# Performance work log

Measured on AMD Instinct MI355X. Metric: run time of the kernel, lower is better.

The kernel has to match this reference:

```python
"""Hybrid decoder layer: differential attention and RG-LRU recurrence as parallel gated branches.

Post-norm DeepNorm trunk: x <- LayerNorm(alpha * x + M(x)), alpha = (2*DEPTH)^(1/4).
M(x): a single combined input projection whose columns are partitioned into
  [q | k | v | attn SiLU gate | rnn input | rnn SiLU gate | attn merge gate | rnn merge gate].
  Branch A: differential attention (8 heads, q1/q2/k1/k2 of dim 64, v of dim 128),
            partial rotary (theta 5e5) on the first 16 dims of every q/k sub-head,
            (softmax1 - lambda*softmax2) V, per-head RMSNorm * (1 - lambda_init), SiLU gate.
  Branch B: width-4 causal depthwise conv -> RG-LRU (block-diagonal r/i gates, c = 8), SiLU gate.
  Each branch is projected to D_MODEL, the two are merged with per-channel sigmoid gates
  computed from x, then one output projection.
Inputs: x (BATCH, SEQ, D_MODEL) float32 plus per-layer parameters (leading DEPTH axis).
Output: (BATCH, SEQ, D_MODEL).
"""
import math
import jax, jax.numpy as jnp
from jax import lax
import numpy as np

D_MODEL = 1024
BATCH = 8
SEQ = 4096
DEPTH = 1

ATTN_HEADS = 8
ATTN_HEAD_DIM = 64
ATTN_V_DIM = 2 * ATTN_HEAD_DIM
QK_WIDTH = ATTN_HEADS * 2 * ATTN_HEAD_DIM
ATTN_WIDTH = ATTN_HEADS * ATTN_V_DIM
ROPE_THETA = 500000.0
ROPE_DIM = ATTN_HEAD_DIM // 4
Q_BLOCK = 128
SUBLN_EPS = 1e-5
RNN_WIDTH = 1024
RNN_BLOCKS = 8
RNN_BLOCK_DIM = RNN_WIDTH // RNN_BLOCKS
CONV_WIDTH = 4
LRU_C = 8.0
LN_EPS = 1e-5

IN_WIDTHS = (QK_WIDTH, QK_WIDTH, ATTN_WIDTH, ATTN_WIDTH, RNN_WIDTH, RNN_WIDTH, D_MODEL, D_MODEL)
IN_WIDTH = sum(IN_WIDTHS)
IN_SPLITS = tuple(int(s) for s in np.cumsum(IN_WIDTHS)[:-1])


def _rope_partial(t, pos):
    inv = ROPE_THETA ** (-jnp.arange(0, ROPE_DIM, 2, dtype=jnp.float32) / ROPE_DIM)
    ang = pos.astype(jnp.float32)[:, None] * inv[None, :]
    cos = jnp.concatenate([jnp.cos(ang), jnp.cos(ang)], -1)[None, :, None, None, :]
    sin = jnp.concatenate([jnp.sin(ang), jnp.sin(ang)], -1)[None, :, None, None, :]
    tr, tp = t[..., :ROPE_DIM], t[..., ROPE_DIM:]
    half = ROPE_DIM // 2
    rot = jnp.concatenate([-tr[..., half:], tr[..., :half]], -1)
    tr = (tr.astype(jnp.float32) * cos + rot.astype(jnp.float32) * sin).astype(t.dtype)
    return jnp.concatenate([tr, tp], -1)


def _diff_attention(q, k, v, lam):
    B, S = q.shape[0], q.shape[1]
    nb = S // Q_BLOCK
    scale = ATTN_HEAD_DIM ** -0.5
    kh = jnp.transpose(k, (0, 2, 3, 1, 4))
    vh = jnp.transpose(v, (0, 2, 1, 3))
    qb = q.reshape(B, nb, Q_BLOCK, ATTN_HEADS, 2, ATTN_HEAD_DIM).transpose(1, 0, 3, 4, 2, 5)
    k_pos = jnp.arange(S)

    def block(args):
        qi, i = args
        s = jnp.einsum('bhmqd,bhmkd->bhmqk', qi, kh).astype(jnp.float32) * scale
        q_pos = i * Q_BLOCK + jnp.arange(Q_BLOCK)
        mask = k_pos[None, :] <= q_pos[:, None]
        p = jax.nn.softmax(jnp.where(mask, s, -jnp.inf), axis=-1)
        a = p[:, :, 0] - lam * p[:, :, 1]
        return jnp.einsum('bhqk,bhkv->bqhv', a.astype(vh.dtype), vh)

    out = lax.map(block, (qb, jnp.arange(nb)))
    return out.transpose(1, 0, 2, 3, 4).reshape(B, S, ATTN_HEADS, ATTN_V_DIM)


def _causal_conv(x, w, b):
    S = x.shape[1]
    xp = jnp.pad(x, ((0, 0), (CONV_WIDTH - 1, 0), (0, 0)))
    out = b
    for j in range(CONV_WIDTH):
        out = out + w[j] * xp[:, j:j + S]
    return out


def _rg_lru(x, w_a, b_a, w_x, b_x, lam_p):
    B, S, C = x.shape
    xb = x.reshape(B, S, RNN_BLOCKS, RNN_BLOCK_DIM)
    r = jax.nn.sigmoid((jnp.einsum('bsnc,ncd->bsnd', xb, w_a) + b_a).astype(jnp.float32)).reshape(B, S, C)
    i = jax.nn.sigmoid((jnp.einsum('bsnc,ncd->bsnd', xb, w_x) + b_x).astype(jnp.float32)).reshape(B, S, C)
    log_a = -LRU_C * r * jax.nn.softplus(-lam_p.astype(jnp.float32))
    a = jnp.exp(log_a)
    u = jnp.sqrt(-jnp.expm1(2.0 * log_a)) * i * x.astype(jnp.float32)

    def comb(left, right):
        a1, b1 = left
        a2, b2 = right
        return a1 * a2, a2 * b1 + b2

    _, h = lax.associative_scan(comb, (a, u), axis=1)
    return h.astype(x.dtype)


def setup_inputs(seed: int = 0) -> dict:
    key = jax.random.key(seed)
    ks = jax.random.split(key, 20)
    beta = (8.0 * DEPTH) ** -0.25
    nrm = lambda k, shape, s: jax.random.normal(k, shape, jnp.float32) * s
    x = jax.random.normal(ks[0], (BATCH, SEQ, D_MODEL), jnp.float32)
    w_in = nrm(ks[1], (DEPTH, D_MODEL, IN_WIDTH), D_MODEL ** -0.5)
    v0, v1 = IN_SPLITS[1], IN_SPLITS[2]
    w_in = w_in.at[:, :, v0:v1].multiply(beta)
    lam_q1 = nrm(ks[2], (DEPTH, ATTN_HEAD_DIM), 0.1)
    lam_k1 = nrm(ks[3], (DEPTH, ATTN_HEAD_DIM), 0.1)
    lam_q2 = nrm(ks[4], (DEPTH, ATTN_HEAD_DIM), 0.1)
    lam_k2 = nrm(ks[5], (DEPTH, ATTN_HEAD_DIM), 0.1)
    subln_g = 1.0 + nrm(ks[6], (DEPTH, ATTN_V_DIM), 0.02)
    conv_w = nrm(ks[7], (DEPTH, CONV_WIDTH, RNN_WIDTH), CONV_WIDTH ** -0.5)
    conv_b = nrm(ks[8], (DEPTH, RNN_WIDTH), 0.01)
    w_a = nrm(ks[9], (DEPTH, RNN_BLOCKS, RNN_BLOCK_DIM, RNN_BLOCK_DIM), RNN_BLOCK_DIM ** -0.5)
    b_a = nrm(ks[10], (DEPTH, RNN_BLOCKS, RNN_BLOCK_DIM), 0.01)
    w_x = nrm(ks[11], (DEPTH, RNN_BLOCKS, RNN_BLOCK_DIM, RNN_BLOCK_DIM), RNN_BLOCK_DIM ** -0.5)
    b_x = nrm(ks[12], (DEPTH, RNN_BLOCKS, RNN_BLOCK_DIM), 0.01)
    a_c = jax.random.uniform(ks[13], (DEPTH, RNN_WIDTH), jnp.float32, 0.9, 0.999)
    a0 = a_c ** (1.0 / LRU_C)
    lru_lambda = jnp.log(a0) - jnp.log1p(-a0)
    merge_b = nrm(ks[14], (DEPTH, 2 * D_MODEL), 0.01)
    w_attn_proj = nrm(ks[15], (DEPTH, ATTN_WIDTH, D_MODEL), ATTN_WIDTH ** -0.5 * beta)
    w_rnn_proj = nrm(ks[16], (DEPTH, RNN_WIDTH, D_MODEL), RNN_WIDTH ** -0.5 * beta)
    w_out = nrm(ks[17], (DEPTH, D_MODEL, D_MODEL), D_MODEL ** -0.5 * beta)
    ln_g = 1.0 + nrm(ks[18], (DEPTH, D_MODEL), 0.02)
    ln_b = nrm(ks[19], (DEPTH, D_MODEL), 0.01)
    return {"x": x, "w_in": w_in, "lam_q1": lam_q1, "lam_k1": lam_k1, "lam_q2": lam_q2,
            "lam_k2": lam_k2, "subln_g": subln_g, "conv_w": conv_w, "conv_b": conv_b,
            "w_a": w_a, "b_a": b_a, "w_x": w_x, "b_x": b_x, "lru_lambda": lru_lambda,
            "merge_b": merge_b, "w_attn_proj": w_attn_proj, "w_rnn_proj": w_rnn_proj,
            "w_out": w_out, "ln_g": ln_g, "ln_b": ln_b}


def reference(x, w_in, lam_q1, lam_k1, lam_q2, lam_k2, subln_g, conv_w, conv_b, w_a, b_a,
              w_x, b_x, lru_lambda, merge_b, w_attn_proj, w_rnn_proj, w_out, ln_g, ln_b):
    B, S, _ = x.shape
    pos = jnp.arange(S)
    alpha = (2.0 * DEPTH) ** 0.25
    for l in range(DEPTH):
        lambda_init = 0.8 - 0.6 * math.exp(-0.3 * l)
        proj = jnp.einsum('bsd,de->bse', x, w_in[l])
        q, k, v, g_att, x_rnn, g_rnn, m_att, m_rnn = jnp.split(proj, IN_SPLITS, axis=-1)

        q = _rope_partial(q.reshape(B, S, ATTN_HEADS, 2, ATTN_HEAD_DIM), pos)
        k = _rope_partial(k.reshape(B, S, ATTN_HEADS, 2, ATTN_HEAD_DIM), pos)
        v = v.reshape(B, S, ATTN_HEADS, ATTN_V_DIM)
        lam = (jnp.exp(jnp.sum(lam_q1[l].astype(jnp.float32) * lam_k1[l].astype(jnp.float32)))
               - jnp.exp(jnp.sum(lam_q2[l].astype(jnp.float32) * lam_k2[l].astype(jnp.float32)))
               + lambda_init)
        o = _diff_attention(q, k, v, lam).astype(jnp.float32)
        o = o * lax.rsqrt(jnp.mean(o * o, axis=-1, keepdims=True) + SUBLN_EPS)
        o = (o * subln_g[l].astype(jnp.float32) * (1.0 - lambda_init)).astype(x.dtype)
        o = o.reshape(B, S, ATTN_WIDTH) * jax.nn.silu(g_att)
        y_att = jnp.einsum('bse,ed->bsd', o, w_attn_proj[l])

        xc = _causal_conv(x_rnn, conv_w[l], conv_b[l])
        h = _rg_lru(xc, w_a[l], b_a[l], w_x[l], b_x[l], lru_lambda[l])
        y_rnn = jnp.einsum('bse,ed->bsd', h * jax.nn.silu(g_rnn), w_rnn_proj[l])

        gates = jax.nn.sigmoid(jnp.concatenate([m_att, m_rnn], -1) + merge_b[l])
        merged = gates[..., :D_MODEL] * y_att + gates[..., D_MODEL:] * y_rnn
        out = jnp.einsum('bsd,de->bse', merged, w_out[l])

        y = (alpha * x + out).astype(jnp.float32)
        mu = jnp.mean(y, axis=-1, keepdims=True)
        var = jnp.mean(jnp.square(y - mu), axis=-1, keepdims=True)
        y = (y - mu) * lax.rsqrt(var + LN_EPS) * ln_g[l].astype(jnp.float32) + ln_b[l].astype(jnp.float32)
        x = y.astype(x.dtype)
    return x
```

## Files before the change

kernel.hip:

```cpp
#include <hip/hip_runtime.h>
#include <cstdio>
#include <cstdint>
namespace pg8 {
#define PG8_LAS __attribute__((address_space(3)))
typedef unsigned short bf16_t;
typedef short bf16x8 __attribute__((ext_vector_type(8)));
typedef float f32x4 __attribute__((ext_vector_type(4)));
typedef unsigned u32x4 __attribute__((ext_vector_type(4)));
constexpr int BM = 256, BK = 64, HALF = 128, HTB = HALF * BK * 2  , STAGE_BYTES = 8 * HTB, NXCD = 8, WGM = 8;

__host__ __device__ __forceinline__ int lds_byte(int r, int c) { const int st = (r >> 4) * 2 + (c >> 5), rr = r & 15, cc = c & 31, ob = rr * 64 + cc * 2; return st * 1024 + (ob ^ (((ob >> 9) & 1) << 5)); }
__host__ __device__ __forceinline__ void stage_rc(int b, int& R, int& C) { const int st = b / 1024, sb = b % 1024, swz = sb ^ (((sb >> 9) & 1) << 5); R = (st >> 1) * 16 + swz / 64; C = (st & 1) * 32 + (swz % 64) / 2; }
__host__ __device__ __forceinline__ int perm32(int rho) { const int n = rho >> 4, i = rho & 15; return 8 * (i >> 2) + 4 * n + (i & 3); }

struct Unit { int pm, pn, seg; };
struct Gemm { const bf16_t* A; const bf16_t* Bt; int M, N, K; const bf16_t* A2; const bf16_t* Bt2; };

struct StaticOrder {
    int nM, nN, nwg, G, c;
    __host__ __device__ void init(int M, int N, int G_, int c_) { nM = M / BM; nN = N / BM; nwg = nM * nN; G = G_; c = c_; }
    __host__ __device__ bool next(int i, Unit& u) const {
        const long L = (long)i * G + c; if (L >= nwg) return false;
        int wgid = (int)L; { const int q = nwg / NXCD, r = nwg % NXCD, xcd = wgid % NXCD, off = wgid / NXCD; wgid = (xcd < r ? xcd * (q + 1) : r * (q + 1) + (xcd - r) * q) + off; }
        const int nig = WGM * nN, gid = wgid / nig, fm = gid * WGM, gsz = (nM - fm) < WGM ? (nM - fm) : WGM;
// ... 500 lines not shown
      #pragma unroll
      for(int i=0;i<4;++i){const int row=i*8+(lane>>3),ch=lane&7; const u32x4 v=*(const u32x4*)(stg+row*64+ch*8);
        bf16*gp=Gw+(long)row*DM+hv*64+ch*8; const u32x4 gt=*(const u32x4*)gp;
        const float4 s0=*(const float4*)(subg+hv*64+ch*8), s1=*(const float4*)(subg+hv*64+ch*8+4);
        const float sg[8]={s0.x,s0.y,s0.z,s0.w,s1.x,s1.y,s1.z,s1.w}; float rr_[8];
        #pragma unroll
        for(int e=0;e<4;++e){ const unsigned vw=v[e], gw=gt[e];
          const float v0=__uint_as_float(vw<<16), v1=__uint_as_float(vw&0xffff0000u), g0=__uint_as_float(gw<<16), g1=__uint_as_float(gw&0xffff0000u);
          rr_[2*e]=v0*sg[2*e]*0.8f*g0/(1.0f+__expf(-g0)); rr_[2*e+1]=v1*sg[2*e+1]*0.8f*g1/(1.0f+__expf(-g1)); }
        u32x4 ov; ov[0]=cvtpk_s(rr_[0],rr_[1]); ov[1]=cvtpk_s(rr_[2],rr_[3]); ov[2]=cvtpk_s(rr_[4],rr_[5]); ov[3]=cvtpk_s(rr_[6],rr_[7]);
        *(u32x4*)gp=ov; }
      asm volatile("s_waitcnt lgkmcnt(0)":::"memory");
    }
  }
  asm volatile("s_waitcnt lgkmcnt(0)\n\ts_barrier":::"memory");
  #undef DMA_K
  #undef DMA_V
  #undef CMASK
  #undef START
  #undef RESC
  #undef ROT
}
constexpr int ATTN_LDS_BYTES=LDS_BYTES;
#undef SBAR
#undef WAIT_BAR
}
#ifndef PG8_SP2
#define PG8_SP2 true
#endif
#ifndef PG8_ALIGN
#define PG8_ALIGN true
#endif
#include <hip/hip_cooperative_groups.h>
namespace cg = cooperative_groups;
#define LAS __attribute__((address_space(3)))
#define GAS __attribute__((address_space(1)))
typedef unsigned short bf16;
typedef unsigned v4u __attribute__((ext_vector_type(4)));
typedef unsigned v2u __attribute__((ext_vector_type(2)));
typedef float f32x4 __attribute__((ext_vector_type(4)));
typedef short bf16x8 __attribute__((ext_vector_type(8)));
#define LDS_WAIT() asm volatile("s_waitcnt lgkmcnt(0)" ::: "memory")
constexpr int NWAVES = 8;
constexpr int BATCH = 8, SEQ = 4096, D = 1024, M = BATCH * SEQ, NPROJ = 8192;
constexpr float LN_EPS = 1e-5f;
constexpr size_t MiB = 1u << 20;
constexpr size_t WS_WIN = 2 * MiB, WS_WAP = 18 * MiB, WS_WRP = 20 * MiB, WS_WOUT = 22 * MiB, WS_ROPE = 24 * MiB;
constexpr size_t WS_S0 = 32 * MiB, SLOT = 64 * MiB;
constexpr size_t WS_STASH = 480 * MiB, WS_END = 512 * MiB;
constexpr int RING_BYTES = 131072, LDS_BYTES = 147456;
static_assert(attn_body::LDS_BYTES <= RING_BYTES && pg8::STAGE_BYTES <= RING_BYTES, "LDS map");

__device__ __forceinline__ unsigned f2bf(float f) { unsigned u = __builtin_bit_cast(unsigned, f); return (u + 0x7fffu + ((u >> 16) & 1u)) >> 16; }
__device__ __forceinline__ unsigned pk2(float lo, float hi) { return f2bf(lo) | (f2bf(hi) << 16); }
__device__ __forceinline__ float bfu(unsigned short h) { return __builtin_bit_cast(float, (unsigned)h << 16); }
__device__ __forceinline__ float wave_sum(float v) {
#pragma unroll
    for (int o = 1; o < 64; o <<= 1) v += __shfl_xor(v, o);
    return v;
}
__device__ __forceinline__ void p0_transpose_item(const float* W, int K, int N, bf16* WT, LAS float* scr, int item, int lane) {
    const int nblk = N / 32, kb = item / nblk, nb = item % nblk, k0 = 64 * kb, n0 = 32 * nb;
#pragma unroll 8
    for (int i = 0; i < 32; ++i) { const int kk = 2 * i + (lane >> 5); scr[kk * 33 + (lane & 31)] = W[(size_t)(k0 + kk) * N + n0 + (lane & 31)]; }
    LDS_WAIT(); asm volatile("" ::: "memory");
    const int c = lane & 7;
#pragma unroll
    for (int j = 0; j < 4; ++j) { const int n = (lane >> 3) + 8 * j; const LAS float* s = scr + (8 * c) * 33 + n;
        v4u o; o.x = pk2(s[0 * 33], s[1 * 33]); o.y = pk2(s[2 * 33], s[3 * 33]); o.z = pk2(s[4 * 33], s[5 * 33]); o.w = pk2(s[6 * 33], s[7 * 33]);
        *(GAS v4u*)(WT + (size_t)(n0 + n) * K + k0 + 8 * c) = o; }
    LDS_WAIT(); asm volatile("" ::: "memory");
}

struct Args { const float* in[20]; float* out; unsigned char* ws; };
// ... 11 lines not shown
        if (r < I_SQ) { p0_transpose_item(w_rp, D, D, Wrp_t, scr, r, lane); continue; } r -= I_SQ;
        p0_transpose_item(w_out, D, D, Wout_t, scr, r, lane);
    }
    for (int m = gw; m < M; m += NGW) {
        const GAS f32x4* xr = (const GAS f32x4*)(x + (size_t)m * D) + lane;
        GAS v2u* o8 = (GAS v2u*)(XB + (size_t)m * D) + lane;
#pragma unroll
        for (int j = 0; j < 4; ++j) { const f32x4 v = xr[64 * j]; v2u w; w.x = pk2(v.x, v.y); w.y = pk2(v.z, v.w); o8[64 * j] = w; }
    }
    for (int e = gw * 64 + lane; e < SEQ * 8; e += NGW * 64) {
        const int pos = e >> 3, j = e & 7;
        const float inv = j == 0 ? 1.0f : j == 1 ? 0.1939227432012558f : j == 2 ? 0.03760603070259094f : j == 3 ? 0.007292664609849453f : j == 4 ? 0.0014142135623842478f
                        : j == 5 ? 0.00027424818836152554f : j == 6 ? 5.318296098266728e-05f : 1.0313386155758053e-05f;
        const float angf = (float)pos * inv;
        const double a = (double)angf, kk = __builtin_rint(a * 0.15915494309189535), r = a - kk * 6.283185307179586;
        const double x2 = r * r; double ts = r, tc = 1.0, sn = r, cs = 1.0;
#pragma unroll
        for (int n = 1; n <= 14; ++n) { tc *= -x2 * (1.0 / (double)((2 * n - 1) * (2 * n))); cs += tc; ts *= -x2 * (1.0 / (double)((2 * n) * (2 * n + 1))); sn += ts; }
        rope[pos * 16 + j] = (float)cs; rope[pos * 16 + 8 + j] = (float)sn;
    }
}

constexpr int RN_A = 0, RN_XCF = 34816, RN_AL = 51200, RN_UL = 68096, RN_SP = 84992, RN_SH = 87040, RN_CARRY = 89088;
__device__ __forceinline__ void rnn_unit(int b, int n, int q, const bf16* XR, bf16* GH, const float* conv_w, const float* conv_b, const float* w_a, const float* b_a, const float* w_x, const float* b_x,
                                         const float* lru_lambda, LAS unsigned char* lds) {
    int tid = threadIdx.x; asm volatile("" : "+v"(tid)); const int lane = tid & 63, wave = __builtin_amdgcn_readfirstlane(tid >> 6);
    const int d0 = q * 32, chb = n * 128;
    const int c8 = tid & 15, tg = tid >> 4;
    float cw[4][8], cb[8];
#pragma unroll
    for (int e = 0; e < 8; ++e) { cb[e] = conv_b[chb + c8 * 8 + e];
#pragma unroll
        for (int j = 0; j < 4; ++j) cw[j][e] = conv_w[j * 1024 + chb + c8 * 8 + e]; }
    const int fr = lane & 15, quad = lane >> 4;
    bf16x8 bfr[4][4];
#pragma unroll
    for (int nt = 0; nt < 4; ++nt) { const float* Wg = (nt < 2 ? w_a : w_x) + (size_t)n * 16384 + d0 + (nt & 1) * 16 + fr;
#pragma unroll
        for (int ks = 0; ks < 4; ++ks) { bf16x8 f;
#pragma unroll
            for (int j = 0; j < 8; ++j) f[j] = (short)f2bf(Wg[(size_t)(ks * 32 + quad * 8 + j) * 128]);
            bfr[nt][ks] = f; } }
    float ba[2], bx[2], sp[2];
#pragma unroll
    for (int h2 = 0; h2 < 2; ++h2) { const int ch = chb + d0 + h2 * 16 + fr; ba[h2] = b_a[ch]; bx[h2] = b_x[ch]; sp[h2] = log1pf(__expf(-lru_lambda[ch])); }
    const int dl = tid & 31, seg = tid >> 5;
    LAS unsigned char* A_l = lds + RN_A; LAS float* xcf = (LAS float*)(lds + RN_XCF); LAS float* aL = (LAS float*)(lds + RN_AL); LAS float* uL = (LAS float*)(lds + RN_UL);
// ... 7 lines not shown
        const int t0 = ck * 128;
        {
            float xr[7][8];
#pragma unroll
            for (int i = 0; i < 7; ++i) { xr[i][0] = pg8::bf_lo(raw[i].x); xr[i][1] = pg8::bf_hi(raw[i].x); xr[i][2] = pg8::bf_lo(raw[i].y); xr[i][3] = pg8::bf_hi(raw[i].y);
                                          xr[i][4] = pg8::bf_lo(raw[i].z); xr[i][5] = pg8::bf_hi(raw[i].z); xr[i][6] = pg8::bf_lo(raw[i].w); xr[i][7] = pg8::bf_hi(raw[i].w); }
#pragma unroll
            for (int tl = 0; tl < 4; ++tl) { float xc[8];
#pragma unroll
                for (int e = 0; e < 8; ++e) { float v = cb[e];
#pragma unroll
                    for (int j = 0; j < 4; ++j) v += cw[j][e] * xr[tl + j][e];
                    xc[e] = v; }
                const int t = tg * 4 + tl;
                v4u w; w.x = pk2(xc[0], xc[1]); w.y = pk2(xc[2], xc[3]); w.z = pk2(xc[4], xc[5]); w.w = pk2(xc[6], xc[7]);
                *(LAS v4u*)(A_l + t * 272 + c8 * 16) = w;
                if ((c8 >> 2) == q) { LAS f32x4* xp = (LAS f32x4*)(xcf + t * 32 + (c8 & 3) * 8); xp[0] = (f32x4){xc[0], xc[1], xc[2], xc[3]}; xp[1] = (f32x4){xc[4], xc[5], xc[6], xc[7]}; }
            }
        }
        if (ck + 1 < SEQ / 128) {
#pragma unroll
            for (int i = 0; i < 7; ++i) { const int tp = t0 + 128 + tg * 4 - 3 + i; raw[i] = *(const GAS v4u*)(XR + (rowbase + tp) * 1024 + chb + c8 * 8); }
        }
        bf16* gp = GH + (rowbase + t0 + seg * 8) * 1024 + chb + d0 + dl;
        unsigned short gv[8];
#pragma unroll
        for (int i = 0; i < 8; ++i) gv[i] = gp[(size_t)i * 1024];
        __syncthreads();
        f32x4 acc[4];
#pragma unroll
        for (int nt = 0; nt < 4; ++nt) acc[nt] = (f32x4){0.f, 0.f, 0.f, 0.f};
#pragma unroll
        for (int ks = 0; ks < 4; ++ks) { const bf16x8 af = *(const LAS bf16x8*)(A_l + (wave * 16 + fr) * 272 + ks * 64 + quad * 16);
#pragma unroll
            for (int nt = 0; nt < 4; ++nt) acc[nt] = __builtin_amdgcn_mfma_f32_16x16x32_bf16(af, bfr[nt][ks], acc[nt], 0, 0, 0); }
#pragma unroll
        for (int h2 = 0; h2 < 2; ++h2)
#pragma unroll
            for (int j = 0; j < 4; ++j) { const int t = wave * 16 + quad * 4 + j, cl = h2 * 16 + fr;
                const float r = 1.f / (1.f + __expf(-(acc[h2][j] + ba[h2]))), ig = 1.f / (1.f + __expf(-(acc[2 + h2][j] + bx[h2])));
                const float la = -8.f * r * sp[h2], av = __expf(la), y = 2.f * la;
                const float em1 = y * (1.f + y * (0.5f + y * (1.f / 6.f + y * (1.f / 24.f + y * (1.f / 120.f + y * (1.f / 720.f + y * (1.f / 5040.f)))))));
                const float uv = sqrtf(-em1) * ig * xcf[t * 32 + cl];
                aL[t * 33 + cl] = av; uL[t * 33 + cl] = uv; }
        __syncthreads();
        float as_[8], us_[8]; float P = 1.f, H = 0.f;
#pragma unroll
        for (int i = 0; i < 8; ++i) { as_[i] = aL[(seg * 8 + i) * 33 + dl]; us_[i] = uL[(seg * 8 + i) * 33 + dl]; H = as_[i] * H + us_[i]; P *= as_[i]; }
        sP[seg * 32 + dl] = P; sH[seg * 32 + dl] = H;
        __syncthreads();
        float h = carry[(ck & 1) * 32 + dl];
        for (int s = 0; s < seg; ++s) h = sP[s * 32 + dl] * h + sH[s * 32 + dl];
#pragma unroll
        for (int i = 0; i < 8; ++i) { h = as_[i] * h + us_[i]; const float g = bfu(gv[i]); gp[(size_t)i * 1024] = (bf16)f2bf(h * g / (1.f + __expf(-g))); }
        if (seg == 15) carry[((ck + 1) & 1) * 32 + dl] = h;
        __syncthreads();
    }
}

__device__ __forceinline__ void ln_row_inplace(float* row, const float* g, const float* bta, int lane) {
    GAS f32x4* xr = (GAS f32x4*)row + lane;
    f32x4 v[4]; float s = 0.f;
#pragma unroll
    for (int j = 0; j < 4; ++j) { v[j] = xr[64 * j]; s += (v[j].x + v[j].y) + (v[j].z + v[j].w); }
    const float mean = wave_sum(s) * (1.f / D); float s2 = 0.f;
#pragma unroll
    for (int j = 0; j < 4; ++j) { v[j] = v[j] - mean; s2 += (v[j].x * v[j].x + v[j].y * v[j].y) + (v[j].z * v[j].z + v[j].w * v[j].w); }
    const float rstd = 1.f / sqrtf(wave_sum(s2) * (1.f / D) + LN_EPS);
#pragma unroll
    for (int j = 0; j < 4; ++j) { const f32x4 gg = *((const GAS f32x4*)g + lane + 64 * j), bb = *((const GAS f32x4*)bta + lane + 64 * j); xr[64 * j] = v[j] * rstd * gg + bb; }
}

__global__ void __launch_bounds__(NWAVES * 64, 2) fwd_megakernel(Args args) {
    extern __shared__ __attribute__((aligned(16))) unsigned char lds[];
    cg::grid_group grid = cg::this_grid();
    LAS unsigned char* L = (LAS unsigned char*)lds;
    const int tid = threadIdx.x, lane = tid & 63, wave = __builtin_amdgcn_readfirstlane(tid >> 6);
    const int G = gridDim.x; const int bx = blockIdx.x; const int vcu = (G % 8 == 0) ? (bx % 8) * (G / 8) + bx / 8 : bx;
    unsigned char* ws = args.ws;
    const float* x = args.in[0];
    bf16* Win_t = (bf16*)(ws + WS_WIN); bf16* Wap_t = (bf16*)(ws + WS_WAP); bf16* Wrp_t = (bf16*)(ws + WS_WRP); bf16* Wout_t = (bf16*)(ws + WS_WOUT); float* rope = (float*)(ws + WS_ROPE);
    bf16* S0 = (bf16*)(ws + WS_S0);
    bf16* S1 = (bf16*)(ws + WS_S0 + 1 * SLOT);
    bf16* S2 = (bf16*)(ws + WS_S0 + 2 * SLOT);
    bf16* S3 = (bf16*)(ws + WS_S0 + 3 * SLOT);
    bf16* S4 = (bf16*)(ws + WS_S0 + 4 * SLOT);
    bf16* S5 = (bf16*)(ws + WS_S0 + 5 * SLOT);
    bf16* S6 = (bf16*)(ws + WS_S0 + 6 * SLOT);
    bf16* D0 = (bf16*)args.out;
    bf16* D1 = D0 + (size_t)M * D;
    float* stash = (float*)(ws + WS_STASH) + (size_t)bx * 32768;

    p0_prologue(x, args.in[1], args.in[15], args.in[16], args.in[17], Win_t, Wap_t, Wrp_t, Wout_t, D0, rope, L, vcu, G, wave, lane);
    grid.sync();
    {
        pg8::Gemm g{D0, Win_t, M, NPROJ, D, nullptr, nullptr}; pg8::StaticOrder S; S.init(M, NPROJ, G, bx);
        pg8::EpiProj E{S0, S1, S2, S3, S4, S5, S6, D1, rope, attn_body::C2, SEQ - 1};
        pg8::gemm_phase<pg8::EpiProj, pg8::StaticOrder, PG8_ALIGN, PG8_SP2>(L, g, S, E);
    }
    grid.sync();
#ifndef NO_RNN
    for (int u = vcu; u < 256; u += G)
        rnn_unit(u >> 5, (u >> 2) & 7, u & 3, S4, S5, args.in[7], args.in[8], args.in[9], args.in[10], args.in[11], args.in[12], args.in[13], L);
#endif
#ifndef NO_ATT
    {
        const float l1 = wave_sum(args.in[2][lane] * args.in[3][lane]), l2 = wave_sum(args.in[4][lane] * args.in[5][lane]);
        const float lam = __builtin_bit_cast(float, __builtin_amdgcn_readfirstlane(__builtin_bit_cast(int, __expf(l1) - __expf(l2) + 0.2f)));
        for (int u = vcu; u < 1024; u += G) {
            const int w = u & 255, i = u >> 8, bh = w >> 2, s = w & 3;
            const int qb = (i == 0) ? s : (i == 1) ? 7 - s : (i == 2) ? 8 + s : 15 - s;
            for (int p = 0; p < 4; ++p)
                attn_body::attn_unit<8>(bh >> 3, bh & 7, qb, p, lam, (const attn_body::bf16*)S0, (const attn_body::bf16*)S1, (const attn_body::bf16*)S2, (attn_body::bf16*)S3, args.in[6], stash, (char*)lds);
        }
    }
#endif
    grid.sync();
    {
        pg8::Gemm g{S3, Wap_t, M, D, D, S5, Wrp_t}; pg8::DualOrder S; S.init(M, D, G, bx);
        pg8::EpiMerge E{S6, D1, args.in[14], S0};
        pg8::gemm_phase<pg8::EpiMerge, pg8::DualOrder, PG8_ALIGN, PG8_SP2>(L, g, S, E);
    }
    grid.sync();
    {
        pg8::Gemm g{S0, Wout_t, M, D, D, nullptr, nullptr}; pg8::StaticOrder S; S.init(M, D, G, bx);
        pg8::EpiResF32 E{x, args.out, 1.189207115002721f};
        pg8::gemm_phase<pg8::EpiResF32, pg8::StaticOrder, PG8_ALIGN, PG8_SP2>(L, g, S, E);
    }
    grid.sync();
    { int t4 = threadIdx.x; asm volatile("" : "+v"(t4)); const int lane4 = t4 & 63, wave4 = __builtin_amdgcn_readfirstlane(t4 >> 6);
    for (int m = vcu * NWAVES + wave4; m < M; m += G * NWAVES) ln_row_inplace(args.out + (size_t)m * D, args.in[18], args.in[19], lane4); }
}

extern "C" void kernel_launch(void* const* d_in, const int* in_sizes, int n_in, void* d_out, int out_size, void* d_ws, size_t ws_size, hipStream_t stream) {
    static int grid = 0;
    if (grid == 0) {
// ... 17 lines not shown
```

Measured before the change: 1.891 ms.

## Process full 128-wide V per attention pass, halving passes from four to two

Adds new attention kernels (attn_unit3 by default, attn_unit2 as a simpler fallback) that compute P·V over the full 128-dim V in one pass per softmax branch, instead of four passes that each handle a half of V. Each branch's QK^T and softmax are therefore computed once rather than twice, which removes redundant score computation and K reloads. The cost is more accumulator registers, a larger V LDS slot, and a new hand-scheduled pipeline that interleaves MFMA, LDS reads and DMA. The RNN unit gains a separate output pointer, and probe-only macros are added.

```diff
diff --git a/kernel.hip b/kernel.hip
--- a/kernel.hip
+++ b/kernel.hip
@@ -546,6 +546,293 @@
   #undef ROT
 }
 constexpr int ATTN_LDS_BYTES=LDS_BYTES;
+constexpr int K2_SLOT=8192, V2_SLOT=16384;
+constexpr int L2_K=0, L2_V=3*K2_SLOT, L2_WS=L2_V+3*V2_SLOT, L2_OST=L2_WS+NW*64*4, LDS2_BYTES=L2_OST+NW*4096;
+__device__ __forceinline__ void attn_unit2(int b,int h,int qb,int m,float lam,const bf16*Q,const bf16*__restrict__ K,const bf16*__restrict__ V,bf16*GO,const float*__restrict__ subg,float*stash,char*shm){
+  int tid=threadIdx.x; asm volatile("":"+v"(tid)); const int lane=tid&63,r32=lane&31,hi=lane>>5; const int wid=__builtin_amdgcn_readfirstlane(tid>>6);
+  const long rowbase=(long)b*SEQ; const int q0=qb*QB;
+  const int qkcol=h*128+m*64, vcol=h*128;
+  const bf16*Qw=Q+(rowbase+q0+wid*QBLK)*DM+qkcol;
+  const bf16*Kh=K+rowbase*DM+qkcol,*Vh=V+rowbase*DM+vcol;
+  const unsigned lds0=(unsigned)(uintptr_t)shm;
+  float*wsf=(float*)(shm+L2_WS)+wid*64;
+  const bf16*ksrc=Kh+(long)lane*DM+wid*8;
+  const bf16*vsrc=Vh+(long)(16*(wid&3)+(lane>>2))*DM+(wid>>2)*32+(lane&3)*8;
+  const unsigned kdst=lds0+L2_K+wid*1024, vdst=lds0+L2_V+wid*1024;
+  #define DMA2(t,s) do{ const long go_=(long)(t)*KVBLK*DM; \
+    glds16(ksrc+go_,(unsigned)__builtin_amdgcn_readfirstlane(kdst+(s)*K2_SLOT)); \
+    glds16(vsrc+go_,(unsigned)__builtin_amdgcn_readfirstlane(vdst+(s)*V2_SLOT)); \
+    glds16(vsrc+go_+64,(unsigned)__builtin_amdgcn_readfirstlane(vdst+(s)*V2_SLOT+8192)); }while(0)
+  const int vb0=(int)(lds0+L2_V)+((lane>>4)&1)*32+(lane&3)*8+(4*hi+((lane&15)>>2))*64;
+  const char*Kbase=shm+L2_K;
+  const int NT=(q0+QB)/KVBLK;
+  asm volatile("s_waitcnt vmcnt(0)":::"memory");
+  bf16x8 qr[4];
+  #pragma unroll
+  for(int d0=0;d0<4;++d0)qr[d0]=*reinterpret_cast<const bf16x8*>(&Qw[(long)r32*DM+d0*16+hi*8]);
+  asm volatile("":"+v"(qr[0]),"+v"(qr[1]),"+v"(qr[2]),"+v"(qr[3])::"memory");
+  DMA2(0,0); DMA2(1,1);
+  float mhat=0.f,l_reg=0.f; f32x16 o[4]; o[0]=f32x16{};o[1]=f32x16{};o[2]=f32x16{};o[3]=f32x16{}; f32x16 negm=f32x16{};
+  const int qrel=wid*QBLK+r32;
+  int slot=0;
+  for(int t=0;t<NT;++t){
+    if(t+1<NT){WAIT_BAR(3);}else{WAIT_BAR(0);}
+    if(t+2<NT){ const int s2=(slot==0)?2:slot-1; DMA2(t+2,s2); }
+    f32x16 p0,p1;
+    qkt(p0,p1,Kbase+slot*K2_SLOT,qr,negm,r32,hi);
+    { const int jb=t-(NT-4); if(jb>=0)cmask(p0,p1,jb,qrel,hi); }
+    float rm=fmaxf(p0[0],p1[0]);
+    #pragma unroll
+    for(int r=1;r<16;++r){rm=fmaxf(rm,p0[r]);rm=fmaxf(rm,p1[r]);}
+    { auto rr=__builtin_amdgcn_permlane32_swap(__float_as_uint(rm),__float_as_uint(rm),false,false); rm=fmaxf(__uint_as_float(rr[0]),__uint_as_float(rr[1])); }
+    if(t==0){ mhat=rm;
+      #pragma unroll
+      for(int r=0;r<16;++r){p0[r]-=rm;p1[r]-=rm;negm[r]=-mhat;}
+    }else if(__any(rm>8.0f)){ const float dl=fmaxf(rm,0.f); mhat+=dl;
+      #pragma unroll
+      for(int r=0;r<16;++r){p0[r]-=dl;p1[r]-=dl;negm[r]=-mhat;}
+      const float f=__builtin_amdgcn_exp2f(-dl); l_reg*=f; if(hi==0)wsf[r32]=f;
+      asm volatile("s_waitcnt lgkmcnt(0)":::"memory");
+      #pragma unroll
+      for(int r=0;r<16;++r){const float fr_=wsf[crow(r,hi)]; o[0][r]*=fr_;o[1][r]*=fr_;o[2][r]*=fr_;o[3][r]*=fr_;}
+    }
+    float sacc=0.f;
+    #pragma unroll
+    for(int r=0;r<16;++r){p0[r]=__builtin_amdgcn_exp2f(p0[r]);p1[r]=__builtin_amdgcn_exp2f(p1[r]);sacc+=p0[r]+p1[r];}
+    l_reg+=sacc;
+    u32x4 pw0,pw1,pw2,pw3;
+    pw0=(u32x4){cvtpk_s(p0[0],p0[1]),cvtpk_s(p0[2],p0[3]),cvtpk_s(p0[4],p0[5]),cvtpk_s(p0[6],p0[7])};
+    pw1=(u32x4){cvtpk_s(p0[8],p0[9]),cvtpk_s(p0[10],p0[11]),cvtpk_s(p0[12],p0[13]),cvtpk_s(p0[14],p0[15])};
+    pw2=(u32x4){cvtpk_s(p1[0],p1[1]),cvtpk_s(p1[2],p1[3]),cvtpk_s(p1[4],p1[5]),cvtpk_s(p1[6],p1[7])};
+    pw3=(u32x4){cvtpk_s(p1[8],p1[9]),cvtpk_s(p1[10],p1[11]),cvtpk_s(p1[12],p1[13]),cvtpk_s(p1[14],p1[15])};
+    const int vb=vb0+slot*V2_SLOT;
+    pv(o,vb,__builtin_bit_cast(bf16x8,pw0),__builtin_bit_cast(bf16x8,pw1),__builtin_bit_cast(bf16x8,pw2),__builtin_bit_cast(bf16x8,pw3));
+    pv(o+2,vb+8192,__builtin_bit_cast(bf16x8,pw0),__builtin_bit_cast(bf16x8,pw1),__builtin_bit_cast(bf16x8,pw2),__builtin_bit_cast(bf16x8,pw3));
+    slot=(slot==2)?0:slot+1;
+  }
+  #undef DMA2
+  {auto rr=__builtin_amdgcn_permlane32_swap(__float_as_uint(l_reg),__float_as_uint(l_reg),false,false);l_reg=__uint_as_float(rr[0])+__uint_as_float(rr[1]);}
+  if(hi==0)wsf[32+r32]=l_reg;asm volatile("s_waitcnt lgkmcnt(0)":::"memory");
+  #pragma unroll
+  for(int r=0;r<16;++r){const float rl=__builtin_amdgcn_rcpf(wsf[32+crow(r,hi)]); o[0][r]*=rl;o[1][r]*=rl;o[2][r]*=rl;o[3][r]*=rl;}
+  float*st=stash+(size_t)(wid*64)*64+lane;
+  if(m==0){
+    #pragma unroll
+    for(int k=0;k<64;++k)st[k*64]=o[k>>4][k&15];
+  }else{
+    #pragma unroll
+    for(int k=0;k<64;++k)o[k>>4][k&15]=st[k*64]-lam*o[k>>4][k&15];
+    #pragma unroll
+    for(int r=0;r<16;++r){
+      float ss=o[0][r]*o[0][r]+o[1][r]*o[1][r]+o[2][r]*o[2][r]+o[3][r]*o[3][r];
+      ss+=__shfl_xor(ss,1);ss+=__shfl_xor(ss,2);ss+=__shfl_xor(ss,4);ss+=__shfl_xor(ss,8);ss+=__shfl_xor(ss,16);
+      const float rs=1.0f/sqrtf(ss*(1.0f/128.0f)+1e-5f);
+      o[0][r]*=rs;o[1][r]*=rs;o[2][r]*=rs;o[3][r]*=rs;}
+    float*stg=(float*)(shm+L2_OST)+wid*1024;
+    bf16*Gw=GO+(rowbase+q0+wid*QBLK)*DM+h*128;
+    #pragma unroll
+    for(int d0=0;d0<4;++d0){
+      #pragma unroll
+      for(int r=0;r<16;++r)stg[crow(r,hi)*32+r32]=o[d0][r];
+      asm volatile("s_waitcnt lgkmcnt(0)":::"memory");
+      #pragma unroll
+      for(int i=0;i<2;++i){const int row=i*16+(lane>>2),ch=lane&3; const float4 va=*(const float4*)(stg+row*32+ch*8), vb_=*(const float4*)(stg+row*32+ch*8+4);
+        bf16*gp=Gw+(long)row*DM+d0*32+ch*8; const u32x4 gt=*(const u32x4*)gp;
+        const float4 s0=*(const float4*)(subg+d0*32+ch*8), s1=*(const float4*)(subg+d0*32+ch*8+4);
+        const float vv[8]={va.x,va.y,va.z,va.w,vb_.x,vb_.y,vb_.z,vb_.w}; const float sg[8]={s0.x,s0.y,s0.z,s0.w,s1.x,s1.y,s1.z,s1.w}; float rr_[8];
+        #pragma unroll
+        for(int e=0;e<4;++e){ const unsigned gw=gt[e]; const float g0=__uint_as_float(gw<<16), g1=__uint_as_float(gw&0xffff0000u);
+          rr_[2*e]=vv[2*e]*sg[2*e]*0.8f*g0/(1.0f+__expf(-g0)); rr_[2*e+1]=vv[2*e+1]*sg[2*e+1]*0.8f*g1/(1.0f+__expf(-g1)); }
+        u32x4 ov; ov[0]=cvtpk_s(rr_[0],rr_[1]); ov[1]=cvtpk_s(rr_[2],rr_[3]); ov[2]=cvtpk_s(rr_[4],rr_[5]); ov[3]=cvtpk_s(rr_[6],rr_[7]);
+        *(u32x4*)gp=ov; }
+      asm volatile("s_waitcnt lgkmcnt(0)":::"memory");
+    }
+  }
+  asm volatile("s_waitcnt lgkmcnt(0)\n\ts_barrier":::"memory");
+}
+template<int THRL> __device__ __forceinline__ void attn_unit3(int b,int h,int qb,int m,float lam,const bf16*Q,const bf16*__restrict__ K,const bf16*__restrict__ V,bf16*GO,const float*__restrict__ subg,float*stash,char*shm){
+  int tid=threadIdx.x; asm volatile("":"+v"(tid)); const int lane=tid&63,r32=lane&31,hi=lane>>5; const int wid=__builtin_amdgcn_readfirstlane(tid>>6);
+  const long rowbase=(long)b*SEQ; const int q0=qb*QB;
+  const int qkcol=h*128+m*64, vcol=h*128;
+  const bf16*Qw=Q+(rowbase+q0+wid*QBLK)*DM+qkcol;
+  const bf16*Kh=K+rowbase*DM+qkcol,*Vh=V+rowbase*DM+vcol;
+  const unsigned lds0=(unsigned)(uintptr_t)shm;
+  float*wsf=(float*)(shm+L2_WS)+wid*64;
+  const bf16*ksrc=Kh+(long)lane*DM+wid*8;
+  const bf16*vsrc=Vh+(long)(16*(wid&3)+(lane>>2))*DM+(wid>>2)*32+(lane&3)*8;
+  const unsigned kdst=lds0+L2_K+wid*1024, vdst=lds0+L2_V+wid*1024;
+  #define DMA_K(t,slot) glds16(ksrc+(long)(t)*KVBLK*DM,(unsigned)__builtin_amdgcn_readfirstlane(kdst+(slot)))
+  #define DMA_V(t,slot) do{ glds16(vsrc+(long)(t)*KVBLK*DM,(unsigned)__builtin_amdgcn_readfirstlane(vdst+2*(slot))); glds16(vsrc+(long)(t)*KVBLK*DM+64,(unsigned)__builtin_amdgcn_readfirstlane(vdst+2*(slot)+8192)); }while(0)
+  const int vb0=(int)(lds0+L2_V)+((lane>>4)&1)*32+(lane&3)*8+(4*hi+((lane&15)>>2))*64;
+  const char*Kbase=shm+L2_K; bf16x8 kf[8];
+  const lds_cptr shm3=(lds_cptr)shm; const lds_cptr kp0=shm3+L2_K+hi*1024+r32*16; const lds_cptr vp0=shm3+L2_V+((lane>>4)&1)*32+(lane&3)*8+(4*hi+((lane&15)>>2))*64;
+  const int NT=(q0+QB)/KVBLK;
+  asm volatile("s_waitcnt vmcnt(0)":::"memory");
+  DMA_K(0,0);DMA_V(0,0);DMA_K(1,SLOTB);
+  bf16x8 qr[4];
+  #pragma unroll
+  for(int d0=0;d0<4;++d0)qr[d0]=*reinterpret_cast<const bf16x8*>(&Qw[(long)r32*DM+d0*16+hi*8]);
+  const lds_cptr qp=shm3+L2_OST+wid*4096+lane*16;
+  #define QLD(j) (*(const __attribute__((address_space(3))) bf16x8*)(qp+(j)*1024))
+  float mhat=0.f,l_reg=0.f;f32x16 o[4];o[0]=f32x16{};o[1]=f32x16{};o[2]=f32x16{};o[3]=f32x16{};
+  const int qrel=wid*QBLK+r32;
+  #define CMASK(P0,P1,t) do{int jb_=(t)-(NT-4); if(jb_>=0)cmask(P0,P1,jb_,qrel,hi);}while(0)
+  bool resc=false;
+  #define START(P0,P1) do{ const float rm=rowmax(P0,P1); resc=false; \
+    { const float dl=rm; mhat=fadd_s(mhat,dl); \
+      _Pragma("unroll") for(int r=0;r<16;++r){P0[r]=fsub_s(P0[r],dl);P1[r]=fsub_s(P1[r],dl);} \
+      } \
+    _Pragma("unroll") for(int r=0;r<16;++r)P0[r]=__builtin_amdgcn_exp2f(P0[r]); }while(0)
+  #define RESC() do{ if(resc){ asm volatile("s_waitcnt lgkmcnt(0)":::"memory"); \
+      _Pragma("unroll") for(int r=0;r<16;++r){const float f_=wsf[crow(r,hi)]; o[0][r]*=f_;o[1][r]*=f_;o[2][r]*=f_;o[3][r]*=f_;} } }while(0)
+  f32x16 pA0,pA1,pB0,pB1;
+  int sl_prev=0,sl_cur=0,sl_next=SLOTB;
+  #define ROT() do{sl_prev=sl_cur;sl_cur=sl_next;sl_next=(sl_next==(NSLOT-1)*SLOTB)?0:sl_next+SLOTB;}while(0)
+  DMA_K(2,2*SLOTB);
+  WAIT_BAR(4);
+  qkt(pA0,pA1,Kbase,qr,f32x16{},r32,hi);asm volatile("s_nop 15\n\ts_nop 7":"+v"(pA0),"+v"(pA1));CMASK(pA0,pA1,0);
+  START(pA0,pA1);
+  _Pragma("unroll") for(int r=0;r<16;++r)pA1[r]=__builtin_amdgcn_exp2f(pA1[r]);
+  #pragma unroll
+  for(int d0=0;d0<4;++d0)*(__attribute__((address_space(3))) bf16x8*)(qp+d0*1024)=qr[d0];
+  WAIT_BAR(0);
+  DMA_K(3,0);DMA_V(1,SLOTB);
+  ROT();
+  kload8(kf,kp0+sl_cur);
+  WAIT_BAR(3);
+  s16x4 vlo[8],vhi[8],wlo[8],whi[8]; u32x4 pw0,pw1,pw2,pw3;
+  #define PKW(P,B) cvtpk_s(P[B],P[B+1])
+  #define PAF(k) __builtin_bit_cast(bf16x8,pw##k)
+  #define VFR(i) (bf16x8){vlo[i][0],vlo[i][1],vlo[i][2],vlo[i][3],vhi[i][0],vhi[i][1],vhi[i][2],vhi[i][3]}
+  #define PIN(x) asm volatile("":"+v"(x))
+  #define MX3(a,b,c) __builtin_fmaxf(__builtin_fmaxf((a),(b)),(c))
+  #define GAPA(MF,A0,A1,A2,A3,W0,W1,PW) do{ MF; sacc+=A0; sacc+=A1; sacc+=A2; sacc+=A3; PIN(sacc); W0; W1; PIN(PW); SBAR(); }while(0)
+  #define EX(v) __builtin_amdgcn_exp2f(v)
+  #define GAPB(MF,X,B) do{ MF; X[B]=EX(X[B]); X[B+1]=EX(X[B+1]); X[B+2]=EX(X[B+2]); X[B+3]=EX(X[B+3]); PIN(X); SBAR(); }while(0)
+  #define GAPB2(MF,X,B) do{ MF; X[B]=EX(X[B]); X[B+1]=EX(X[B+1]); PIN(X); SBAR(); }while(0)
+  #define WFR(i) (bf16x8){wlo[i][0],wlo[i][1],wlo[i][2],wlo[i][3],whi[i][0],whi[i][1],whi[i][2],whi[i][3]}
+  #define WRD(i) do{ wlo[i]=vtr(vp_+(8192+((i)>>2)*4096+((i)&3)*1024)); whi[i]=vtr(vp_+(8192+((i)>>2)*4096+((i)&3)*1024+512)); }while(0)
+  #define VRD(i) do{ vlo[i]=vtr(vp_+(((i)>>2)*4096+((i)&3)*1024)); vhi[i]=vtr(vp_+(((i)>>2)*4096+((i)&3)*1024+512)); }while(0)
+  #define KRD(G,j) do{ if(G){ kload2(kf,kp0+sl_next,j); SBAR(); } }while(0)
+  #define STEP(C0,C1,P0,P1,t,GK,GV,GL) do{ SBAR(); \
+    const lds_cptr vp_=vp0+2*sl_prev; \
+    bf16x8 qa=QLD(0),qb=QLD(1); VRD(0); SBAR(); float sacc=(P0[0]+P0[1]); \
+    GAPA(C0=__builtin_amdgcn_mfma_f32_32x32x16_bf16(kf[0],qa,f32x16{},0,0,0), P0[2],P0[3],P0[4],P0[5],     pw0[0]=PKW(P0,0), pw0[1]=PKW(P0,2), pw0); \
+    VRD(4); SBAR(); GAPA(C1=__builtin_amdgcn_mfma_f32_32x32x16_bf16(kf[1],qa,f32x16{},0,0,0), P0[6],P0[7],P0[8],P0[9],     pw0[2]=PKW(P0,4), pw0[3]=PKW(P0,6), pw0); \
+    qa=QLD(2); VRD(1); SBAR(); GAPA(C0=__builtin_amdgcn_mfma_f32_32x32x16_bf16(kf[2],qb,C0,0,0,0),   P0[10],P0[11],P0[12],P0[13], pw1[0]=PKW(P0,8), pw1[1]=PKW(P0,10), pw1); \
+    VRD(5); SBAR(); GAPA(C1=__builtin_amdgcn_mfma_f32_32x32x16_bf16(kf[3],qb,C1,0,0,0),   P0[14],P0[15],P1[0],P1[1],   pw1[2]=PKW(P0,12),pw1[3]=PKW(P0,14), pw1); \
+    qb=QLD(3); VRD(2); SBAR(); GAPA(C0=__builtin_amdgcn_mfma_f32_32x32x16_bf16(kf[4],qa,C0,0,0,0),   P1[2],P1[3],P1[4],P1[5],     pw2[0]=PKW(P1,0), pw2[1]=PKW(P1,2), pw2); \
+    VRD(6); SBAR(); GAPA(C1=__builtin_amdgcn_mfma_f32_32x32x16_bf16(kf[5],qa,C1,0,0,0),   P1[6],P1[7],P1[8],P1[9],     pw2[2]=PKW(P1,4), pw2[3]=PKW(P1,6), pw2); \
+    VRD(3); SBAR(); GAPA(C0=__builtin_amdgcn_mfma_f32_32x32x16_bf16(kf[6],qb,C0,0,0,0),   P1[10],P1[11],P1[12],P1[13], pw3[0]=PKW(P1,8), pw3[1]=PKW(P1,10), pw3); \
+    VRD(7); SBAR(); GAPA(C1=__builtin_amdgcn_mfma_f32_32x32x16_bf16(kf[7],qb,C1,0,0,0),   P1[14],P1[15],0.f,0.f,       pw3[2]=PKW(P1,12),pw3[3]=PKW(P1,14), pw3); \
+    l_reg+=sacc; \
+    _Pragma("unroll") for(int r=0;r<16;++r){C0[r]-=mhat;C1[r]-=mhat;} \
+    if(GK){DMA_K((t)+3,sl_cur);} if(GV){DMA_V((t)+1,sl_next);} \
+    CMASK(C0,C1,t); \
+    { float a=MX3(C0[0],C0[1],C1[0]),b=MX3(C0[2],C0[3],C1[1]); a=MX3(a,C1[2],C1[3]); \
+      _Pragma("unroll") for(int r=4;r<16;r+=4){a=MX3(a,C0[r],C0[r+1]);b=MX3(b,C0[r+2],C0[r+3]);a=MX3(a,C1[r],C1[r+1]);b=MX3(b,C1[r+2],C1[r+3]);} \
+      float rm=__builtin_fmaxf(a,b); { auto rr=__builtin_amdgcn_permlane32_swap(__float_as_uint(rm),__float_as_uint(rm),false,false); rm=__builtin_fmaxf(__uint_as_float(rr[0]),__uint_as_float(rr[1])); } \
+      resc=false; \
+      if(__builtin_expect(__any(rm>(float)THRL),0)){ const float dl=__builtin_fmaxf(rm,0.f); mhat+=dl; \
+        _Pragma("unroll") for(int r=0;r<16;++r){C0[r]-=dl;C1[r]-=dl;} \
+        const float f=__builtin_amdgcn_exp2f(-dl); l_reg*=f; if(hi==0)wsf[r32]=f; resc=true; } } \
+    SBAR(); \
+    GAPB2(o[0]=__builtin_amdgcn_mfma_f32_32x32x16_bf16(PAF(0),VFR(0),o[0],0,0,0), C0,0); \
+    GAPB2(o[1]=__builtin_amdgcn_mfma_f32_32x32x16_bf16(PAF(0),VFR(4),o[1],0,0,0), C0,2); \
+    KRD(GL,0); GAPB2(o[0]=__builtin_amdgcn_mfma_f32_32x32x16_bf16(PAF(1),VFR(1),o[0],0,0,0), C0,4); \
+    KRD(GL,1); GAPB2(o[1]=__builtin_amdgcn_mfma_f32_32x32x16_bf16(PAF(1),VFR(5),o[1],0,0,0), C0,6); \
+    KRD(GL,2); WRD(0); SBAR(); GAPB2(o[0]=__builtin_amdgcn_mfma_f32_32x32x16_bf16(PAF(2),VFR(2),o[0],0,0,0), C0,8); \
+    KRD(GL,3); WRD(4); SBAR(); GAPB2(o[1]=__builtin_amdgcn_mfma_f32_32x32x16_bf16(PAF(2),VFR(6),o[1],0,0,0), C0,10); \
+    WRD(1); SBAR(); GAPB2(o[0]=__builtin_amdgcn_mfma_f32_32x32x16_bf16(PAF(3),VFR(3),o[0],0,0,0), C0,12); \
+    WRD(5); SBAR(); GAPB2(o[1]=__builtin_amdgcn_mfma_f32_32x32x16_bf16(PAF(3),VFR(7),o[1],0,0,0), C0,14); \
+    WRD(2); SBAR(); GAPB2(o[2]=__builtin_amdgcn_mfma_f32_32x32x16_bf16(PAF(0),WFR(0),o[2],0,0,0), C1,0); \
+    WRD(6); SBAR(); GAPB2(o[3]=__builtin_amdgcn_mfma_f32_32x32x16_bf16(PAF(0),WFR(4),o[3],0,0,0), C1,2); \
+    WRD(3); SBAR(); GAPB2(o[2]=__builtin_amdgcn_mfma_f32_32x32x16_bf16(PAF(1),WFR(1),o[2],0,0,0), C1,4); \
+    WRD(7); SBAR(); GAPB2(o[3]=__builtin_amdgcn_mfma_f32_32x32x16_bf16(PAF(1),WFR(5),o[3],0,0,0), C1,6); \
+    GAPB2(o[2]=__builtin_amdgcn_mfma_f32_32x32x16_bf16(PAF(2),WFR(2),o[2],0,0,0), C1,8); \
+    GAPB2(o[3]=__builtin_amdgcn_mfma_f32_32x32x16_bf16(PAF(2),WFR(6),o[3],0,0,0), C1,10); \
+    GAPB2(o[2]=__builtin_amdgcn_mfma_f32_32x32x16_bf16(PAF(3),WFR(3),o[2],0,0,0), C1,12); \
+    GAPB2(o[3]=__builtin_amdgcn_mfma_f32_32x32x16_bf16(PAF(3),WFR(7),o[3],0,0,0), C1,14); \
+    }while(0)
+  int t=1;
+  #undef CMASK
+  #define CMASK(P0,P1,t) do{}while(0)
+  for(;t+5<NT;t+=2){
+    STEP(pB0,pB1,pA0,pA1,t,true,true,true);     WAIT_BAR(3); RESC(); ROT();
+    STEP(pA0,pA1,pB0,pB1,t+1,true,true,true);   WAIT_BAR(3); RESC(); ROT();
+  }
+  #undef CMASK
+  #define CMASK(P0,P1,t) do{int jb_=(t)-(NT-4); if(jb_>=0)cmask(P0,P1,jb_,qrel,hi);}while(0)
+  #define ENDW(tt) do{ if((tt)+3<NT){WAIT_BAR(3);} else if((tt)+2<NT){WAIT_BAR(2);} else {WAIT_BAR(0);} }while(0)
+  for(;t+1<NT;t+=2){
+    STEP(pB0,pB1,pA0,pA1,t,(t+3<NT),(t+1<NT),(t+1<NT));       ENDW(t);   RESC(); ROT();
+    STEP(pA0,pA1,pB0,pB1,t+1,(t+4<NT),(t+2<NT),(t+2<NT));     ENDW(t+1); RESC(); ROT();
+  }
+  STEP(pB0,pB1,pA0,pA1,NT-1,false,false,false); RESC();
+  { float sacc=pB0[0]+pB0[1]; _Pragma("unroll") for(int r=2;r<16;++r)sacc+=pB0[r]; _Pragma("unroll") for(int r=0;r<16;++r)sacc+=pB1[r]; l_reg+=sacc;
+    pw0=(u32x4){PKW(pB0,0),PKW(pB0,2),PKW(pB0,4),PKW(pB0,6)};pw1=(u32x4){PKW(pB0,8),PKW(pB0,10),PKW(pB0,12),PKW(pB0,14)};pw2=(u32x4){PKW(pB1,0),PKW(pB1,2),PKW(pB1,4),PKW(pB1,6)};pw3=(u32x4){PKW(pB1,8),PKW(pB1,10),PKW(pB1,12),PKW(pB1,14)};
+    SBAR(); pv(o,vb0+2*sl_cur,PAF(0),PAF(1),PAF(2),PAF(3)); pv(o+2,vb0+2*sl_cur+8192,PAF(0),PAF(1),PAF(2),PAF(3)); }
+  #undef PKW
+  #undef PAF
+  #undef VFR
+  #undef PIN
+  #undef MX3
+  #undef GAPA
+  #undef GAPB
+  #undef GAPB2
+  #undef QLD
+  #undef WFR
+  #undef WRD
+  #undef EX
+  #undef VRD
+  #undef KRD
+  #undef STEP
+  #undef ENDW
+  {auto rr=__builtin_amdgcn_permlane32_swap(__float_as_uint(l_reg),__float_as_uint(l_reg),false,false);l_reg=__uint_as_float(rr[0])+__uint_as_float(rr[1]);}
+  if(hi==0)wsf[32+r32]=l_reg;asm volatile("s_waitcnt lgkmcnt(0)":::"memory");
+  #pragma unroll
+  for(int r=0;r<16;++r){const float rl=__builtin_amdgcn_rcpf(wsf[32+crow(r,hi)]); o[0][r]*=rl;o[1][r]*=rl;o[2][r]*=rl;o[3][r]*=rl;}
+  float*st=stash+(size_t)(wid*64)*64+lane;
+  if(m==0){
+    #pragma unroll
+    for(int k=0;k<64;++k)st[k*64]=o[k>>4][k&15];
+  }else{
+    #pragma unroll
+    for(int k=0;k<64;++k)o[k>>4][k&15]=st[k*64]-lam*o[k>>4][k&15];
+    #pragma unroll
+    for(int r=0;r<16;++r){
+      float ss=o[0][r]*o[0][r]+o[1][r]*o[1][r]+o[2][r]*o[2][r]+o[3][r]*o[3][r];
+      ss+=__shfl_xor(ss,1);ss+=__shfl_xor(ss,2);ss+=__shfl_xor(ss,4);ss+=__shfl_xor(ss,8);ss+=__shfl_xor(ss,16);
+      const float rs=1.0f/sqrtf(ss*(1.0f/128.0f)+1e-5f);
+      o[0][r]*=rs;o[1][r]*=rs;o[2][r]*=rs;o[3][r]*=rs;}
+    float*stg=(float*)(shm+L2_OST)+wid*1024;
+    bf16*Gw=GO+(rowbase+q0+wid*QBLK)*DM+h*128;
+    #pragma unroll
+    for(int d0=0;d0<4;++d0){
+      #pragma unroll
+      for(int r=0;r<16;++r)stg[crow(r,hi)*32+r32]=o[d0][r];
+      asm volatile("s_waitcnt lgkmcnt(0)":::"memory");
+      #pragma unroll
+      for(int i=0;i<2;++i){const int row=i*16+(lane>>2),ch=lane&3; const float4 va=*(const float4*)(stg+row*32+ch*8), vb_=*(const float4*)(stg+row*32+ch*8+4);
+        bf16*gp=Gw+(long)row*DM+d0*32+ch*8; const u32x4 gt=*(const u32x4*)gp;
+        const float4 s0=*(const float4*)(subg+d0*32+ch*8), s1=*(const float4*)(subg+d0*32+ch*8+4);
+        const float vv[8]={va.x,va.y,va.z,va.w,vb_.x,vb_.y,vb_.z,vb_.w}; const float sg[8]={s0.x,s0.y,s0.z,s0.w,s1.x,s1.y,s1.z,s1.w}; float rr_[8];
+        #pragma unroll
+        for(int e=0;e<4;++e){ const unsigned gw=gt[e]; const float g0=__uint_as_float(gw<<16), g1=__uint_as_float(gw&0xffff0000u);
+          rr_[2*e]=vv[2*e]*sg[2*e]*0.8f*g0/(1.0f+__expf(-g0)); rr_[2*e+1]=vv[2*e+1]*sg[2*e+1]*0.8f*g1/(1.0f+__expf(-g1)); }
+        u32x4 ov; ov[0]=cvtpk_s(rr_[0],rr_[1]); ov[1]=cvtpk_s(rr_[2],rr_[3]); ov[2]=cvtpk_s(rr_[4],rr_[5]); ov[3]=cvtpk_s(rr_[6],rr_[7]);
+        *(u32x4*)gp=ov; }
+      asm volatile("s_waitcnt lgkmcnt(0)":::"memory");
+    }
+  }
+  asm volatile("s_waitcnt lgkmcnt(0)\n\ts_barrier":::"memory");
+  #undef DMA_K
+  #undef DMA_V
+  #undef CMASK
+  #undef START
+  #undef RESC
+  #undef ROT
+}
 #undef SBAR
 #undef WAIT_BAR
 }
@@ -554,6 +841,11 @@
 #endif
 #ifndef PG8_ALIGN
 #define PG8_ALIGN true
+#endif
+#ifndef ATTN_SIMPLE
+#define ATTN_UNIT attn_unit3<8>
+#else
+#define ATTN_UNIT attn_unit2
 #endif
 #include <hip/hip_cooperative_groups.h>
 namespace cg = cooperative_groups;
@@ -573,7 +865,7 @@
 constexpr size_t WS_S0 = 32 * MiB, SLOT = 64 * MiB;
 constexpr size_t WS_STASH = 480 * MiB, WS_END = 512 * MiB;
 constexpr int RING_BYTES = 131072, LDS_BYTES = 147456;
-static_assert(attn_body::LDS_BYTES <= RING_BYTES && pg8::STAGE_BYTES <= RING_BYTES, "LDS map");
+static_assert(attn_body::LDS_BYTES <= RING_BYTES && attn_body::LDS2_BYTES <= RING_BYTES && pg8::STAGE_BYTES <= RING_BYTES, "LDS map");
 
 __device__ __forceinline__ unsigned f2bf(float f) { unsigned u = __builtin_bit_cast(unsigned, f); return (u + 0x7fffu + ((u >> 16) & 1u)) >> 16; }
 __device__ __forceinline__ unsigned pk2(float lo, float hi) { return f2bf(lo) | (f2bf(hi) << 16); }
@@ -631,7 +923,7 @@
 }
 
 constexpr int RN_A = 0, RN_XCF = 34816, RN_AL = 51200, RN_UL = 68096, RN_SP = 84992, RN_SH = 87040, RN_CARRY = 89088;
-__device__ __forceinline__ void rnn_unit(int b, int n, int q, const bf16* XR, bf16* GH, const float* conv_w, const float* conv_b, const float* w_a, const float* b_a, const float* w_x, const float* b_x,
+__device__ __forceinline__ void rnn_unit(int b, int n, int q, const bf16* XR, bf16* GH, bf16* HO, const float* conv_w, const float* conv_b, const float* w_a, const float* b_a, const float* w_x, const float* b_x,
                                          const float* lru_lambda, LAS unsigned char* lds) {
     int tid = threadIdx.x; asm volatile("" : "+v"(tid)); const int lane = tid & 63, wave = __builtin_amdgcn_readfirstlane(tid >> 6);
     const int d0 = q * 32, chb = n * 128;
@@ -685,7 +977,7 @@
 #pragma unroll
             for (int i = 0; i < 7; ++i) { const int tp = t0 + 128 + tg * 4 - 3 + i; raw[i] = *(const GAS v4u*)(XR + (rowbase + tp) * 1024 + chb + c8 * 8); }
         }
-        bf16* gp = GH + (rowbase + t0 + seg * 8) * 1024 + chb + d0 + dl;
+        const size_t goff = (rowbase + t0 + seg * 8) * 1024 + chb + d0 + dl; const bf16* gp = GH + goff; bf16* hp = HO + goff;
         unsigned short gv[8];
 #pragma unroll
         for (int i = 0; i < 8; ++i) gv[i] = gp[(size_t)i * 1024];
@@ -715,7 +1007,7 @@
         float h = carry[(ck & 1) * 32 + dl];
         for (int s = 0; s < seg; ++s) h = sP[s * 32 + dl] * h + sH[s * 32 + dl];
 #pragma unroll
-        for (int i = 0; i < 8; ++i) { h = as_[i] * h + us_[i]; const float g = bfu(gv[i]); gp[(size_t)i * 1024] = (bf16)f2bf(h * g / (1.f + __expf(-g))); }
+        for (int i = 0; i < 8; ++i) { h = as_[i] * h + us_[i]; const float g = bfu(gv[i]); hp[(size_t)i * 1024] = (bf16)f2bf(h * g / (1.f + __expf(-g))); }
         if (seg == 15) carry[((ck + 1) & 1) * 32 + dl] = h;
         __syncthreads();
     }
@@ -760,11 +1052,19 @@
         pg8::Gemm g{D0, Win_t, M, NPROJ, D, nullptr, nullptr}; pg8::StaticOrder S; S.init(M, NPROJ, G, bx);
         pg8::EpiProj E{S0, S1, S2, S3, S4, S5, S6, D1, rope, attn_body::C2, SEQ - 1};
         pg8::gemm_phase<pg8::EpiProj, pg8::StaticOrder, PG8_ALIGN, PG8_SP2>(L, g, S, E);
+#ifdef PROBE_P1X2
+        __syncthreads();
+        pg8::gemm_phase<pg8::EpiProj, pg8::StaticOrder, PG8_ALIGN, PG8_SP2>(L, g, S, E);
+#endif
     }
     grid.sync();
 #ifndef NO_RNN
+#ifdef PROBE_RNN2
     for (int u = vcu; u < 256; u += G)
-        rnn_unit(u >> 5, (u >> 2) & 7, u & 3, S4, S5, args.in[7], args.in[8], args.in[9], args.in[10], args.in[11], args.in[12], args.in[13], L);
+        rnn_unit(u >> 5, (u >> 2) & 7, u & 3, S4, S5, D0, args.in[7], args.in[8], args.in[9], args.in[10], args.in[11], args.in[12], args.in[13], L);
+#endif
+    for (int u = vcu; u < 256; u += G)
+        rnn_unit(u >> 5, (u >> 2) & 7, u & 3, S4, S5, S5, args.in[7], args.in[8], args.in[9], args.in[10], args.in[11], args.in[12], args.in[13], L);
 #endif
 #ifndef NO_ATT
     {
@@ -773,8 +1073,13 @@
         for (int u = vcu; u < 1024; u += G) {
             const int w = u & 255, i = u >> 8, bh = w >> 2, s = w & 3;
             const int qb = (i == 0) ? s : (i == 1) ? 7 - s : (i == 2) ? 8 + s : 15 - s;
+#ifdef ATTN_4PASS
             for (int p = 0; p < 4; ++p)
                 attn_body::attn_unit<8>(bh >> 3, bh & 7, qb, p, lam, (const attn_body::bf16*)S0, (const attn_body::bf16*)S1, (const attn_body::bf16*)S2, (attn_body::bf16*)S3, args.in[6], stash, (char*)lds);
+#else
+            for (int p = 0; p < 2; ++p)
+                attn_body::ATTN_UNIT(bh >> 3, bh & 7, qb, p, lam, (const attn_body::bf16*)S0, (const attn_body::bf16*)S1, (const attn_body::bf16*)S2, (attn_body::bf16*)S3, args.in[6], stash, (char*)lds);
+#endif
         }
     }
 #endif
```

Result: faster. 1.709 ms (-9.6%).
